# Performance work log

Measured on AMD Instinct MI355X. Metric: run time of the kernel, lower is better.

Reference implementation:

```python
"""One inference step of a 1-layer hybrid decoder trunk (Hymba-style parallel head groups).

Each layer: RMSNorm -> ONE combined input projection whose columns are split into
  [q (8 heads x 64) | k (2 kv heads x 64) | v (2 x 64) | RG-LRU x-branch (512) | RG-LRU gelu gate branch (512)]
  head group A: sliding-window (128) grouped-query attention with learned per-head sinks and ALiBi,
                computed in banded 128-query blocks (each block reads its own and the previous key block)
  head group B: Griffin recurrent branch: width-4 causal depthwise conv -> RG-LRU (lax.scan) -> * gelu(gate)
  concat [A (512) | B (512)] -> ONE output projection -> residual add
  RMSNorm -> SwiGLU FFN (hidden 2816) -> residual add
final RMSNorm.

Inputs:
  x_prompt   (BATCH, SEQ, D_MODEL)            new sequences, positions 0..SEQ-1
  x_sample   (DEC_BATCH, DEC_SEQ, D_MODEL)    new tokens at positions PAST_LEN..PAST_LEN+DEC_SEQ-1
  cache_k    (DEPTH, DEC_BATCH, WINDOW, N_KV_HEADS, HEAD_DIM)  keys of the last WINDOW past positions (oldest first)
  cache_v    (DEPTH, DEC_BATCH, WINDOW, N_KV_HEADS, HEAD_DIM)  values of the last WINDOW past positions
  state_conv (DEPTH, DEC_BATCH, CONV_W-1, LRU_W)   last 3 conv-input rows of the RG-LRU branch
  state_h    (DEPTH, DEC_BATCH, LRU_W)             RG-LRU hidden state after position PAST_LEN-1
  weights (leading DEPTH axis) and g_final (D_MODEL,)
Outputs (tuple):
  y_prompt        (BATCH, SEQ, D_MODEL)
  y_sample        (DEC_BATCH, DEC_SEQ, D_MODEL)
  new_k_prompt    (DEPTH, BATCH, WINDOW, N_KV_HEADS, HEAD_DIM)
  new_v_prompt    (DEPTH, BATCH, WINDOW, N_KV_HEADS, HEAD_DIM)
  new_conv_prompt (DEPTH, BATCH, CONV_W-1, LRU_W)
  new_h_prompt    (DEPTH, BATCH, LRU_W)
  new_k_sample    (DEPTH, DEC_BATCH, WINDOW, N_KV_HEADS, HEAD_DIM)
  new_v_sample    (DEPTH, DEC_BATCH, WINDOW, N_KV_HEADS, HEAD_DIM)
  new_conv_sample (DEPTH, DEC_BATCH, CONV_W-1, LRU_W)
  new_h_sample    (DEPTH, DEC_BATCH, LRU_W)
"""
import jax, jax.numpy as jnp
from jax import lax

D_MODEL = 1024
BATCH = 4
SEQ = 8192
DEPTH = 1
DEC_BATCH = 128
DEC_SEQ = 4

N_HEADS = 8
N_KV_HEADS = 2
HEAD_DIM = 64
GROUP = N_HEADS // N_KV_HEADS
ATTN_W = N_HEADS * HEAD_DIM
KV_W = N_KV_HEADS * HEAD_DIM
WINDOW = 128
LRU_W = D_MODEL // 2
LRU_BLOCKS = 8
LRU_BW = LRU_W // LRU_BLOCKS
CONV_W = 4
LRU_C = 8.0
MIX_W = ATTN_W + LRU_W
IN_W = ATTN_W + 2 * KV_W + 2 * LRU_W
Q_END = ATTN_W
K_END = Q_END + KV_W
V_END = K_END + KV_W
X_END = V_END + LRU_W
D_FF = -(-8 * D_MODEL // (3 * 256)) * 256
EPS = 1e-6
NEG = -1e30


def _rmsnorm(x, g):
    xf = x.astype(jnp.float32)
    y = xf * lax.rsqrt(jnp.mean(xf * xf, axis=-1, keepdims=True) + EPS) * g.astype(jnp.float32)
    return y.astype(x.dtype)


def _alibi_slopes():
    return jnp.exp2(-8.0 * jnp.arange(1, N_HEADS + 1, dtype=jnp.float32) / N_HEADS)


def _sink_attend(q, kb, vb, dist, sinks):
    s = jnp.einsum('bnqkgd,bnskd->bnkgqs', q, kb).astype(jnp.float32) * (HEAD_DIM ** -0.5)
    slopes = _alibi_slopes().reshape(N_KV_HEADS, GROUP, 1, 1)
    valid = ((dist >= 0) & (dist < WINDOW))[None, :, None, None]
    distf = dist.astype(jnp.float32)[None, :, None, None]
    s = jnp.where(valid, s - slopes * distf, NEG)
    sink = sinks.astype(jnp.float32).reshape(N_KV_HEADS, GROUP, 1, 1)
    m = jnp.maximum(jnp.max(s, axis=-1, keepdims=True), sink)
    p = jnp.exp(s - m)
    p = p / (jnp.sum(p, axis=-1, keepdims=True) + jnp.exp(sink - m))
    out = jnp.einsum('bnkgqs,bnskd->bnqkgd', p.astype(vb.dtype), vb)
    B, n, Tq = out.shape[:3]
    return out.reshape(B, n * Tq, ATTN_W)


def _attn_prompt(q, k, v, sinks):
    B, T = q.shape[:2]
    nb = T // WINDOW
    qb = q.reshape(B, nb, WINDOW, N_KV_HEADS, GROUP, HEAD_DIM)

    def band(t):
        tb = t.reshape(B, nb, WINDOW, N_KV_HEADS, HEAD_DIM)
        prev = jnp.pad(tb[:, :-1], ((0, 0), (1, 0), (0, 0), (0, 0), (0, 0)))
        return jnp.concatenate([prev, tb], axis=2)

    i = jnp.arange(WINDOW)[:, None]
    j = jnp.arange(2 * WINDOW)[None, :]
    d = WINDOW + i - j
    first = (jnp.arange(nb)[:, None, None] == 0) & (j[None] < WINDOW)
    dist = jnp.where(first, -1, d[None])
    out = _sink_attend(qb, band(k), band(v), dist, sinks)
    return out, k[:, -WINDOW:], v[:, -WINDOW:]


def _attn_sample(q, k, v, ck, cv, sinks):
    T = q.shape[1]
    kall = jnp.concatenate([ck.astype(k.dtype), k], axis=1)
    vall = jnp.concatenate([cv.astype(v.dtype), v], axis=1)
    i = jnp.arange(T)[:, None]
    j = jnp.arange(WINDOW + T)[None, :]
    dist = (WINDOW + i - j)[None]
    out = _sink_attend(q[:, None], kall[:, None], vall[:, None], dist, sinks)
    return out, kall[:, -WINDOW:], vall[:, -WINDOW:]


def _causal_conv(x, prefix, w, b):
    T = x.shape[1]
    xp = jnp.concatenate([prefix.astype(x.dtype), x], axis=1)
    out = b + w[0] * xp[:, 0:T]
    for kk in range(1, CONV_W):
        out = out + w[kk] * xp[:, kk:kk + T]
    return out, xp[:, T:]


def _block_diag(x, w, b):
    B, T = x.shape[:2]
    xr = x.reshape(B, T, LRU_BLOCKS, LRU_BW)
    return jnp.einsum('btnd,nde->btne', xr, w).reshape(B, T, LRU_W) + b


def _rg_lru(x, h0, w_a, b_a, w_i, b_i, lam):
    xf = x.astype(jnp.float32)
    r = jax.nn.sigmoid(_block_diag(x, w_a, b_a).astype(jnp.float32))
    ig = jax.nn.sigmoid(_block_diag(x, w_i, b_i).astype(jnp.float32))
    log_a = -LRU_C * r * jax.nn.softplus(-lam.astype(jnp.float32))
    a = jnp.exp(log_a)
    bterm = jnp.sqrt(-jnp.expm1(2.0 * log_a)) * (ig * xf)

    def step(h, ab):
        a_t, b_t = ab
        h = a_t * h + b_t
        return h, h

    h_last, hs = lax.scan(step, h0.astype(jnp.float32), (jnp.swapaxes(a, 0, 1), jnp.swapaxes(bterm, 0, 1)))
    return jnp.swapaxes(hs, 0, 1).astype(x.dtype), h_last


def _layer(x, mode, ck, cv, conv_prefix, h0, g_mix, w_in, b_in, attn_sinks, conv_w, conv_b,
           w_a, b_a, w_i, b_i, lam, w_out, b_out, g_ffn, w_ffn_in, w_ffn_out):
    B, T, _ = x.shape
    u = _rmsnorm(x, g_mix)
    z = u @ w_in + b_in
    q, k, v, xb, yb = jnp.split(z, [Q_END, K_END, V_END, X_END], axis=-1)
    q = q.reshape(B, T, N_KV_HEADS, GROUP, HEAD_DIM)
    k = k.reshape(B, T, N_KV_HEADS, HEAD_DIM)
    v = v.reshape(B, T, N_KV_HEADS, HEAD_DIM)
    if mode == 'prompt':
        attn, nk, nv = _attn_prompt(q, k, v, attn_sinks)
    else:
        attn, nk, nv = _attn_sample(q, k, v, ck, cv, attn_sinks)
    xc, nconv = _causal_conv(xb, conv_prefix, conv_w, conv_b)
    lru, nh = _rg_lru(xc, h0, w_a, b_a, w_i, b_i, lam)
    mix = jnp.concatenate([attn, lru * jax.nn.gelu(yb)], axis=-1)
    h = x + mix @ w_out + b_out
    gate, up = jnp.split(_rmsnorm(h, g_ffn) @ w_ffn_in, [D_FF], axis=-1)
    y = h + (jax.nn.silu(gate) * up) @ w_ffn_out
    return y, nk, nv, nconv, nh


def setup_inputs(seed: int = 0) -> dict:
    key = jax.random.key(seed)
    ks = jax.random.split(key, 23)

    def nrm(k, shape, scale):
        return jax.random.normal(k, shape, jnp.float32) * scale

    u = jax.random.uniform(ks[16], (DEPTH, LRU_W), jnp.float32, minval=0.9, maxval=0.999)
    return {
        'x_prompt': nrm(ks[0], (BATCH, SEQ, D_MODEL), 1.0),
        'x_sample': nrm(ks[1], (DEC_BATCH, DEC_SEQ, D_MODEL), 1.0),
        'cache_k': nrm(ks[2], (DEPTH, DEC_BATCH, WINDOW, N_KV_HEADS, HEAD_DIM), 1.0),
        'cache_v': nrm(ks[3], (DEPTH, DEC_BATCH, WINDOW, N_KV_HEADS, HEAD_DIM), 1.0),
        'state_conv': nrm(ks[4], (DEPTH, DEC_BATCH, CONV_W - 1, LRU_W), 1.0),
        'state_h': nrm(ks[5], (DEPTH, DEC_BATCH, LRU_W), 0.5),
        'g_mix': 1.0 + nrm(ks[6], (DEPTH, D_MODEL), 0.02),
        'w_in': nrm(ks[7], (DEPTH, D_MODEL, IN_W), D_MODEL ** -0.5),
        'b_in': nrm(ks[8], (DEPTH, IN_W), 0.02),
        'attn_sinks': nrm(ks[9], (DEPTH, N_HEADS), 0.5),
        'conv_w': nrm(ks[10], (DEPTH, CONV_W, LRU_W), CONV_W ** -0.5),
        'conv_b': nrm(ks[11], (DEPTH, LRU_W), 0.02),
        'w_a': nrm(ks[12], (DEPTH, LRU_BLOCKS, LRU_BW, LRU_BW), LRU_BW ** -0.5),
        'b_a': nrm(ks[13], (DEPTH, LRU_W), 0.02),
        'w_i': nrm(ks[14], (DEPTH, LRU_BLOCKS, LRU_BW, LRU_BW), LRU_BW ** -0.5),
        'b_i': nrm(ks[15], (DEPTH, LRU_W), 0.02),
        'lam': jnp.log(u) - jnp.log1p(-u),
        'w_out': nrm(ks[17], (DEPTH, MIX_W, D_MODEL), MIX_W ** -0.5),
        'b_out': nrm(ks[18], (DEPTH, D_MODEL), 0.02),
        'g_ffn': 1.0 + nrm(ks[19], (DEPTH, D_MODEL), 0.02),
        'w_ffn_in': nrm(ks[20], (DEPTH, D_MODEL, 2 * D_FF), D_MODEL ** -0.5),
        'w_ffn_out': nrm(ks[21], (DEPTH, D_FF, D_MODEL), D_FF ** -0.5),
        'g_final': 1.0 + nrm(ks[22], (D_MODEL,), 0.02),
    }


def reference(x_prompt, x_sample, cache_k, cache_v, state_conv, state_h, g_mix, w_in, b_in,
              attn_sinks, conv_w, conv_b, w_a, b_a, w_i, b_i, lam, w_out, b_out, g_ffn,
              w_ffn_in, w_ffn_out, g_final):
    yp, ys = x_prompt, x_sample
    pk, pv, pc, ph, sk, sv, sc, sh = [], [], [], [], [], [], [], []
    conv0 = jnp.zeros((x_prompt.shape[0], CONV_W - 1, LRU_W), x_prompt.dtype)
    h_zero = jnp.zeros((x_prompt.shape[0], LRU_W), jnp.float32)
    for l in range(DEPTH):
        lp = (g_mix[l], w_in[l], b_in[l], attn_sinks[l], conv_w[l], conv_b[l], w_a[l], b_a[l],
              w_i[l], b_i[l], lam[l], w_out[l], b_out[l], g_ffn[l], w_ffn_in[l], w_ffn_out[l])
        yp, k1, v1, c1, h1 = _layer(yp, 'prompt', None, None, conv0, h_zero, *lp)
        ys, k2, v2, c2, h2 = _layer(ys, 'sample', cache_k[l], cache_v[l], state_conv[l], state_h[l], *lp)
        pk.append(k1); pv.append(v1); pc.append(c1); ph.append(h1)
        sk.append(k2); sv.append(v2); sc.append(c2); sh.append(h2)
    y_prompt = _rmsnorm(yp, g_final)
    y_sample = _rmsnorm(ys, g_final)
    return (y_prompt, y_sample,
            jnp.stack(pk), jnp.stack(pv), jnp.stack(pc), jnp.stack(ph),
            jnp.stack(sk), jnp.stack(sv), jnp.stack(sc), jnp.stack(sh))
```

## Files before the change

### kernel.hip

```cpp
#include <hip/hip_runtime.h>
#include <hip/hip_cooperative_groups.h>
#include <cstdio>
#include <cstdint>
namespace cg = cooperative_groups;
namespace pg8 {
#define PG8_LAS __attribute__((address_space(3)))
typedef unsigned short bf16_t;
typedef short bf16x8 __attribute__((ext_vector_type(8)));
typedef float f32x4 __attribute__((ext_vector_type(4)));
typedef unsigned u32x4 __attribute__((ext_vector_type(4)));
constexpr int BM = 256, BK = 64, HALF = 128, HTB = HALF * BK * 2  , STAGE_BYTES = 8 * HTB, NXCD = 8, WGM = 8;

__host__ __device__ __forceinline__ int lds_byte(int r, int c) { const int st = (r >> 4) * 2 + (c >> 5), rr = r & 15, cc = c & 31, ob = rr * 64 + cc * 2; return st * 1024 + (ob ^ (((ob >> 9) & 1) << 5)); }
__host__ __device__ __forceinline__ void stage_rc(int b, int& R, int& C) { const int st = b / 1024, sb = b % 1024, swz = sb ^ (((sb >> 9) & 1) << 5); R = (st >> 1) * 16 + swz / 64; C = (st & 1) * 32 + (swz % 64) / 2; }
__host__ __device__ __forceinline__ int perm32(int rho) { const int n = rho >> 4, i = rho & 15; return 8 * (i >> 2) + 4 * n + (i & 3); }

struct Unit { int pm, pn; };
struct Gemm { const bf16_t* A; const bf16_t* Bt; int M, N, K; };

struct StaticOrder {
    int nM, nN, nwg, G, c;
    __host__ __device__ void init(int M, int N, int G_, int c_) { nM = M / BM; nN = N / BM; nwg = nM * nN; G = G_; c = c_; }
    __host__ __device__ bool next(int i, Unit& u) const {
        const long L = (long)i * G + c; if (L >= nwg) return false;
// ... 337 lines not shown
    }
    for (int idx = gt; idx < 2 * 128 * 3968; idx += NGT) {
        const int which = idx / (128 * 3968), r = idx % (128 * 3968), sb = r / 3968, e = r % 3968;
        const f32x4 v = *(const f32x4*)((which ? p.in[3] : p.in[2]) + (size_t)sb * 16384 + 512 + 4 * e);
        *(f32x4*)(p.out + (which ? O_VS : O_KS) + (size_t)sb * 16384 + 4 * e) = v;
    }
    const float* gm = p.in[6];
    f32x4 gv[4];
#pragma unroll
    for (int j = 0; j < 4; ++j) gv[j] = *(const f32x4*)(gm + 256 * j + 4 * lane);
    bf16* XN = (bf16*)(ws + WS_XN);
    for (int row = gw; row < MROWS; row += NGW) {
        const float* xr = row < NPROMPT ? p.in[0] + (size_t)row * 1024 : p.in[1] + (size_t)(row - NPROMPT) * 1024;
        f32x4 v[4]; float s = 0.f;
#pragma unroll
        for (int j = 0; j < 4; ++j) { v[j] = *(const f32x4*)(xr + 256 * j + 4 * lane); s += (v[j][0] * v[j][0] + v[j][1] * v[j][1]) + (v[j][2] * v[j][2] + v[j][3] * v[j][3]); }
        const float rstd = __builtin_amdgcn_rsqf(wave_sum(s) * (1.0f / 1024.0f) + EPS);
#pragma unroll
        for (int j = 0; j < 4; ++j) { const f32x4 o = v[j] * rstd * gv[j]; u32x2 w; w.x = pk2(o[0], o[1]); w.y = pk2(o[2], o[3]); *(u32x2*)(XN + (size_t)row * 1024 + 256 * j + 4 * lane) = w; }
    }
}

__device__ __forceinline__ void attn_prompt_unit(const Params& p, LAS unsigned char* lds, int unit, int tid, int wave, int lane) {
    const int kvh = unit & 1, nb = (unit >> 1) & 63, b = unit >> 7;
    const bf16* Qb = (const bf16*)(p.ws + WS_Q); const bf16* Kb = (const bf16*)(p.ws + WS_K); const bf16* Vb = (const bf16*)(p.ws + WS_V); bf16* MIX = (bf16*)(p.ws + WS_MIX);
    LAS unsigned char* Ks = lds; LAS unsigned char* Vs = lds + 36864;
    const int rowbase = b * SEQ + nb * 128;
#pragma unroll
    for (int i = 0; i < 4; ++i) {
        const int idx = tid + 512 * i, jr = idx >> 3, ck = idx & 7; const int grow = rowbase - 128 + jr;
        u32x4 kv = {0u, 0u, 0u, 0u}, vv = {0u, 0u, 0u, 0u};
        if (nb > 0 || jr >= 128) { kv = *(const u32x4*)(Kb + (size_t)grow * 128 + kvh * 64 + ck * 8); vv = *(const u32x4*)(Vb + (size_t)grow * 128 + kvh * 64 + ck * 8); }
        *(LAS u32x4*)(Ks + jr * 144 + ck * 16) = kv; *(LAS u32x4*)(Vs + jr * 192 + ck * 16) = vv;
    }
    __syncthreads();
    const int g = wave & 3, hh = kvh * 4 + g, c = lane & 31, h = lane >> 5;
    const float slope2 = exp2f(-(float)(hh + 1)) * LOG2E, sink2 = p.in[9][hh] * LOG2E;
#pragma unroll 1
    for (int ci = 0; ci < 2; ++ci) {
        const int r0 = 32 * ((wave >> 2) * 2 + ci);
        bf16x8 qf[4];
#pragma unroll
        for (int s = 0; s < 4; ++s) qf[s] = *(const bf16x8*)(Qb + (size_t)(rowbase + r0 + c) * 512 + hh * 64 + 16 * s + 8 * h);
        f32x16 S[5];
#pragma unroll
        for (int kt = 0; kt < 5; ++kt) {
#pragma unroll
            for (int r = 0; r < 16; ++r) S[kt][r] = 0.f;
#pragma unroll
            for (int s = 0; s < 4; ++s) { const bf16x8 kf = *(const LAS bf16x8*)(Ks + (r0 + 32 * kt + c) * 144 + (16 * s + 8 * h) * 2); S[kt] = __builtin_amdgcn_mfma_f32_32x32x16_bf16(kf, qf[s], S[kt], 0, 0, 0); }
        }
        float m = sink2;
        int base = 128 + c - 4 * h;
        asm volatile("" : "+v"(base));
        const float t0 = -slope2 * (float)base;
#pragma unroll
        for (int kt = 0; kt < 5; ++kt)
#pragma unroll
            for (int r = 0; r < 16; ++r) {
                const int K = 32 * kt + (r & 3) + 8 * (r >> 2);
                float sv = __builtin_fmaf(slope2, (float)K, S[kt][r] + t0);
                if (kt == 0) sv = (base - K < 128) ? sv : -1e30f;
                if (kt == 4) sv = (base - K >= 0) ? sv : -1e30f;
                S[kt][r] = sv;
            }
        if (nb == 0) {
#pragma unroll
            for (int kt = 0; kt < 5; ++kt)
#pragma unroll
                for (int r = 0; r < 16; ++r) { const int K = 32 * kt + (r & 3) + 8 * (r >> 2); if (r0 + 4 * h + K < 128) S[kt][r] = -1e30f; }
        }
#pragma unroll
        for (int kt = 0; kt < 5; ++kt)
#pragma unroll
            for (int r = 0; r < 16; ++r) m = fmaxf(m, S[kt][r]);
        m = fmaxf(m, __shfl_xor(m, 32));
        float l = 0.f;
#pragma unroll
        for (int kt = 0; kt < 5; ++kt)
#pragma unroll
            for (int r = 0; r < 16; ++r) { const float pv = __builtin_amdgcn_exp2f(S[kt][r] - m); S[kt][r] = pv; l += pv; }
        l += __shfl_xor(l, 32); l += __builtin_amdgcn_exp2f(sink2 - m);
        const float inv = 1.0f / l;
        f32x16 O0, O1;
#pragma unroll
        for (int r = 0; r < 16; ++r) { O0[r] = 0.f; O1[r] = 0.f; }
        const int vlane = ((lane & 15) >> 2) * 192 + (16 * ((lane >> 4) & 1) + 4 * (lane & 3)) * 2 + 4 * h * 192;
#pragma unroll
        for (int kt = 0; kt < 5; ++kt)
#pragma unroll
            for (int s = 0; s < 2; ++s) {
                u32x4 pw;
                pw.x = pk2(S[kt][8 * s + 0] * inv, S[kt][8 * s + 1] * inv); pw.y = pk2(S[kt][8 * s + 2] * inv, S[kt][8 * s + 3] * inv);
                pw.z = pk2(S[kt][8 * s + 4] * inv, S[kt][8 * s + 5] * inv); pw.w = pk2(S[kt][8 * s + 6] * inv, S[kt][8 * s + 7] * inv);
                const bf16x8 pa = __builtin_bit_cast(bf16x8, pw);
                const int kb = r0 + 32 * kt + 16 * s;
#pragma unroll
                for (int nt = 0; nt < 2; ++nt) {
                    const s16x4 v0 = __builtin_amdgcn_ds_read_tr16_b64_v4i16((LAS s16x4*)(Vs + kb * 192 + vlane + nt * 64));
                    const s16x4 v1 = __builtin_amdgcn_ds_read_tr16_b64_v4i16((LAS s16x4*)(Vs + (kb + 8) * 192 + vlane + nt * 64));
                    bf16x8 vb; vb[0] = v0[0]; vb[1] = v0[1]; vb[2] = v0[2]; vb[3] = v0[3]; vb[4] = v1[0]; vb[5] = v1[1]; vb[6] = v1[2]; vb[7] = v1[3];
                    if (nt == 0) O0 = __builtin_amdgcn_mfma_f32_32x32x16_bf16(pa, vb, O0, 0, 0, 0); else O1 = __builtin_amdgcn_mfma_f32_32x32x16_bf16(pa, vb, O1, 0, 0, 0);
                }
                asm volatile("" ::: "memory");
            }
#pragma unroll
        for (int r = 0; r < 16; ++r) {
            const int qrow = r0 + (r & 3) + 8 * (r >> 2) + 4 * h;
            bf16* o = MIX + (size_t)(rowbase + qrow) * 1024 + hh * 64 + c;
            o[0] = f2bf(O0[r]); o[32] = f2bf(O1[r]);
        }
    }
    __syncthreads();
}

__device__ __forceinline__ void attn_sample_unit(const Params& p, LAS unsigned char* lds, int unit, int tid, int wave, int lane) {
    const int kvh = unit & 1, sb = unit >> 1;
    const bf16* Qb = (const bf16*)(p.ws + WS_Q); bf16* MIX = (bf16*)(p.ws + WS_MIX);
    LAS float* Kf = (LAS float*)lds; LAS float* Vf = Kf + 132 * 65; LAS float* Qf = Vf + 132 * 64; LAS float* Pf = Qf + 1024;
    for (int i = 0; i < 17; ++i) {
        const int idx = tid + 512 * i;
        if (idx < 132 * 64) {
            const int j = idx >> 6, d = idx & 63; float kv, vv;
            if (j < 4) { const size_t o = ((size_t)(sb * 128 + j) * 2 + kvh) * 64 + d; kv = p.in[2][o]; vv = p.in[3][o]; }
            else { const size_t o = (size_t)(sb * 128 + j - 4) * 128 + kvh * 64 + d; kv = p.out[O_KS + o]; vv = p.out[O_VS + o]; }
            Kf[j * 65 + d] = kv; Vf[j * 64 + d] = vv;
        }
    }
#pragma unroll
    for (int i = 0; i < 2; ++i) { const int idx = tid + 512 * i, rr = idx >> 6, d = idx & 63;
        Qf[idx] = bf2f(Qb[(size_t)(NPROMPT + sb * 4 + (rr & 3)) * 512 + (kvh * 4 + (rr >> 2)) * 64 + d]); }
    __syncthreads();
#pragma unroll 1
    for (int r2 = 0; r2 < 2; ++r2) {
        const int rr = wave * 2 + r2, g = rr >> 2, it = rr & 3, hh = kvh * 4 + g;
        const float slope2 = exp2f(-(float)(hh + 1)) * LOG2E, sink2 = p.in[9][hh] * LOG2E;
        float sc[3]; float m = sink2;
#pragma unroll
        for (int kk = 0; kk < 3; ++kk) {
            const int j = lane + 64 * kk, jj = j < 132 ? j : 131; float s = 0.f;
#pragma unroll 8
            for (int d = 0; d < 64; ++d) s += Qf[rr * 64 + d] * Kf[jj * 65 + d];
            const int dist = 128 + it - j; const bool valid = (j < 132) && (dist >= 0) && (dist < 128);
            sc[kk] = valid ? s - slope2 * (float)dist : -1e30f; m = fmaxf(m, sc[kk]);
        }
        m = wave_max(m);
        float l = 0.f;
#pragma unroll
        for (int kk = 0; kk < 3; ++kk) { sc[kk] = __builtin_amdgcn_exp2f(sc[kk] - m); l += sc[kk]; }
        l = wave_sum(l) + __builtin_amdgcn_exp2f(sink2 - m);
        const float inv = 1.0f / l;
#pragma unroll
        for (int kk = 0; kk < 3; ++kk) { const int j = lane + 64 * kk; if (j < 132) Pf[wave * 136 + j] = sc[kk] * inv; }
        __syncthreads();
        float o = 0.f;
#pragma unroll 4
        for (int j = 0; j < 132; ++j) o += Pf[wave * 136 + j] * Vf[j * 64 + lane];
        MIX[(size_t)(NPROMPT + sb * 4 + it) * 1024 + hh * 64 + lane] = f2bf(o);
        __syncthreads();
    }
}

template <int MODE>
__device__ __forceinline__ void lru_unit(const Params& p, LAS unsigned char* lds, int unit, int wave, int lane) {
    const int n = wave, cp = lane & 31, th = lane >> 5, c = lane & 31, h = lane >> 5;
    LAS unsigned char* xcs = lds + wave * 9216;
    const bf16* XB = (const bf16*)(p.ws + WS_XB); const bf16* GY = (const bf16*)(p.ws + WS_GY); bf16* MIX = (bf16*)(p.ws + WS_MIX);
    const bf16* WA = (const bf16*)(p.ws + WS_WA); const bf16* WI = (const bf16*)(p.ws + WS_WI);
    float* SUMA = (float*)(p.ws + WS_SUMA); float* SUMB = (float*)(p.ws + WS_SUMB);
    const int b = unit >> 7, chunk = unit & 127;
    const int rowbase = MODE < 2 ? b * SEQ + chunk * 64 : NPROMPT + unit * 32;
    {
        const int ch2 = n * 64 + 2 * cp;
        const float* cw = p.in[10]; const float* cb = p.in[11];
        const float w0a = cw[ch2], w0b = cw[ch2 + 1], w1a = cw[512 + ch2], w1b = cw[512 + ch2 + 1], w2a = cw[1024 + ch2], w2b = cw[1024 + ch2 + 1], w3a = cw[1536 + ch2], w3b = cw[1536 + ch2 + 1];
        const float bia = cb[ch2], bib = cb[ch2 + 1];
        if (MODE < 2) {
            const int tl0 = th * 32;
            float xa[3], xb[3];
#pragma unroll
            for (int i = 0; i < 3; ++i) {
                const int tl = tl0 - 3 + i; unsigned v = 0u;
                if (chunk > 0 || tl >= 0) v = *(const unsigned*)(XB + (size_t)(rowbase + tl) * 512 + ch2);
                xa[i] = bf2f((unsigned short)(v & 0xffffu)); xb[i] = bf2f((unsigned short)(v >> 16));
            }
#pragma unroll
            for (int t = 0; t < 32; ++t) {
                const unsigned v = *(const unsigned*)(XB + (size_t)(rowbase + tl0 + t) * 512 + ch2);
                const float x3a = bf2f((unsigned short)(v & 0xffffu)), x3b = bf2f((unsigned short)(v >> 16));
                const float ya = bia + w0a * xa[0] + w1a * xa[1] + w2a * xa[2] + w3a * x3a, yb = bib + w0b * xb[0] + w1b * xb[1] + w2b * xb[2] + w3b * x3b;
                *(LAS unsigned*)(xcs + (tl0 + t) * 144 + cp * 4) = pk2(ya, yb);
                xa[0] = xa[1]; xa[1] = xa[2]; xa[2] = x3a; xb[0] = xb[1]; xb[1] = xb[2]; xb[2] = x3b;
            }
        } else {
            const float* sc = p.in[4];
#pragma unroll
            for (int q = 0; q < 4; ++q) {
                const int bi = th * 4 + q, sb = unit * 8 + bi;
                float ia[7], ib[7];
#pragma unroll
                for (int i = 0; i < 3; ++i) { ia[i] = sc[(size_t)(sb * 3 + i) * 512 + ch2]; ib[i] = sc[(size_t)(sb * 3 + i) * 512 + ch2 + 1]; }
#pragma unroll
                for (int i = 0; i < 4; ++i) { const unsigned v = *(const unsigned*)(XB + (size_t)(rowbase + bi * 4 + i) * 512 + ch2); ia[3 + i] = bf2f((unsigned short)(v & 0xffffu)); ib[3 + i] = bf2f((unsigned short)(v >> 16)); }
#pragma unroll
                for (int i = 0; i < 4; ++i) {
                    const float ya = bia + w0a * ia[i] + w1a * ia[i + 1] + w2a * ia[i + 2] + w3a * ia[i + 3], yb = bib + w0b * ib[i] + w1b * ib[i + 1] + w2b * ib[i + 2] + w3b * ib[i + 3];
                    *(LAS unsigned*)(xcs + (bi * 4 + i) * 144 + cp * 4) = pk2(ya, yb);
                }
            }
        }
    }
    float hin = 0.f;
    if (MODE == 1) {
        const float* sa = SUMA + (size_t)(b * 128) * 512 + n * 64 + lane; const float* sbp = SUMB + (size_t)(b * 128) * 512 + n * 64 + lane;
        int j = 0;
        for (; j + 8 <= chunk; j += 8) {
            float aa[8], bb[8];
#pragma unroll
            for (int q = 0; q < 8; ++q) { aa[q] = sa[(size_t)(j + q) * 512]; bb[q] = sbp[(size_t)(j + q) * 512]; }
#pragma unroll
            for (int q = 0; q < 8; ++q) hin = aa[q] * hin + bb[q];
        }
        for (; j < chunk; ++j) hin = sa[(size_t)j * 512] * hin + sbp[(size_t)j * 512];
    }
    __syncthreads();
#pragma unroll 1
    for (int et = 0; et < 2; ++et) {
        const int chl = et * 32 + c, ch = n * 64 + chl;
        const float ba = p.in[13][ch], bi_ = p.in[15][ch], lam = p.in[16][ch];
        const float sp8 = 8.0f * log1pf(__expf(-lam));
        bf16x8 wa[4], wi[4];
#pragma unroll
        for (int s = 0; s < 4; ++s) { wa[s] = *(const bf16x8*)(WA + (size_t)(n * 64 + chl) * 64 + 16 * s + 8 * h); wi[s] = *(const bf16x8*)(WI + (size_t)(n * 64 + chl) * 64 + 16 * s + 8 * h); }
        float hcar = MODE == 1 ? __shfl(hin, chl) : 0.f;
        float Atot = 1.f;
#pragma unroll 1
        for (int tt = 0; tt < (MODE == 2 ? 1 : 2); ++tt) {
            f32x16 accA, accI;
#pragma unroll
            for (int r = 0; r < 16; ++r) { accA[r] = 0.f; accI[r] = 0.f; }
#pragma unroll
            for (int s = 0; s < 4; ++s) {
                const bf16x8 af = *(const LAS bf16x8*)(xcs + (tt * 32 + c) * 144 + (16 * s + 8 * h) * 2);
                accA = __builtin_amdgcn_mfma_f32_32x32x16_bf16(af, wa[s], accA, 0, 0, 0);
                accI = __builtin_amdgcn_mfma_f32_32x32x16_bf16(af, wi[s], accI, 0, 0, 0);
            }
            float av[16], bv[16];
#pragma unroll
            for (int r = 0; r < 16; ++r) {
                const int tok = tt * 32 + (r & 3) + 8 * (r >> 2) + 4 * h;
                const float xcv = bf2f(*(const LAS unsigned short*)(xcs + tok * 144 + chl * 2));
                const float rg = fast_sigmoid(accA[r] + ba), ig = fast_sigmoid(accI[r] + bi_);
                const float a = __expf(-sp8 * rg);
                av[r] = a; bv[r] = sqrtf(fmaxf(1.0f - a * a, 0.f)) * ig * xcv;
            }
            if (MODE < 2) {
                float Ae[4], Be[4], Ao[4], Bo[4];
#pragma unroll
                for (int g = 0; g < 4; ++g) {
                    const float A = (av[4 * g] * av[4 * g + 1]) * (av[4 * g + 2] * av[4 * g + 3]);
                    const float B = ((bv[4 * g] * av[4 * g + 1] + bv[4 * g + 1]) * av[4 * g + 2] + bv[4 * g + 2]) * av[4 * g + 3] + bv[4 * g + 3];
                    const float pA = __shfl_xor(A, 32), pB = __shfl_xor(B, 32);
                    Ae[g] = h ? pA : A; Be[g] = h ? pB : B; Ao[g] = h ? A : pA; Bo[g] = h ? B : pB;
                }
                float hs[4]; float x = hcar;
#pragma unroll
                for (int g = 0; g < 4; ++g) { const float he = x; x = Ae[g] * x + Be[g]; const float ho = x; x = Ao[g] * x + Bo[g]; hs[g] = h ? ho : he; Atot *= Ae[g] * Ao[g]; }
                hcar = x;
                if (MODE == 1) {
#pragma unroll
                    for (int g = 0; g < 4; ++g) {
                        float y = hs[g];
#pragma unroll
                        for (int i = 0; i < 4; ++i) {
                            y = av[4 * g + i] * y + bv[4 * g + i];
                            const int row = rowbase + tt * 32 + 8 * g + 4 * h + i;
                            const float gy = bf2f(GY[(size_t)row * 512 + ch]);
                            MIX[(size_t)row * 1024 + 512 + ch] = f2bf(y * gy);
                        }
                    }
                }
            } else {
#pragma unroll
                for (int g = 0; g < 4; ++g) {
                    const int sb = unit * 8 + 2 * g + h;
                    float y = p.in[5][(size_t)sb * 512 + ch];
#pragma unroll
                    for (int i = 0; i < 4; ++i) {
                        y = av[4 * g + i] * y + bv[4 * g + i];
                        const int row = rowbase + 8 * g + 4 * h + i;
                        const float gy = bf2f(GY[(size_t)row * 512 + ch]);
                        MIX[(size_t)row * 1024 + 512 + ch] = f2bf(y * gy);
                    }
                    p.out[O_HS + (size_t)sb * 512 + ch] = y;
                }
            }
        }
        if (MODE == 0 && h == 0) { SUMA[(size_t)(b * 128 + chunk) * 512 + ch] = Atot; SUMB[(size_t)(b * 128 + chunk) * 512 + ch] = hcar; }
        if (MODE == 1 && chunk == 127 && h == 0) p.out[O_HP + (size_t)b * 512 + ch] = hcar;
    }
    __syncthreads();
}

__global__ void __launch_bounds__(512, 2) fwd(Params p) {
    extern __shared__ __attribute__((aligned(16))) unsigned char lds_raw[];
    LAS unsigned char* lds = (LAS unsigned char*)lds_raw;
    const int tid = threadIdx.x, lane = tid & 63, wave = __builtin_amdgcn_readfirstlane(tid >> 6);
    const int lo = p.ph_lo, hi = p.ph_hi, G = gridDim.x;
    unsigned char* ws = p.ws;
#ifdef ONLY_PH
#define IN_PH(k) ((k) == ONLY_PH)
#else
#define IN_PH(k) (lo <= (k) && (k) < hi)
#endif
#define REPS(k)
#define SEAM(k) do { if (lo <= (k) && (k) + 1 < hi) cg::this_grid().sync(); } while (0)

    if (IN_PH(0)) { p0_prologue(p, lds, tid, wave, lane); if (DUP_PH == 0) p0_prologue(p, lds, tid, wave, lane); }
    SEAM(0);
    if (IN_PH(1)) REPS(1) {
        pg8::Gemm g{(const bf16*)(ws + WS_XN), (const bf16*)(ws + WS_WIN), MROWS, IN_W, 1024}; ProbeOrder<DUP_PH == 1> S; S.init(MROWS, IN_W, G, (int)blockIdx.x);
        Epi1 E{p.in[8], (bf16*)(ws + WS_Q), (bf16*)(ws + WS_K), (bf16*)(ws + WS_V), (bf16*)(ws + WS_XB), (bf16*)(ws + WS_GY), p.out};
        pg8::gemm_phase<Epi1, ProbeOrder<DUP_PH == 1>, true, true>(lds, g, S, E);
    }
    SEAM(1);
    if (IN_PH(2)) {
#pragma unroll 1
        for (int u = blockIdx.x; u < (DUP_PH == 20 ? 1024 : 512); u += G) attn_prompt_unit(p, lds, u & 511, tid, wave, lane);
#pragma unroll 1
        for (int u = blockIdx.x; u < (DUP_PH == 21 ? 1024 : 512); u += G) lru_unit<0>(p, lds, u & 511, wave, lane);
#pragma unroll 1
        for (int u = blockIdx.x; u < (DUP_PH == 22 ? 512 : 256); u += G) attn_sample_unit(p, lds, u & 255, tid, wave, lane);
    }
    SEAM(2);
    if (IN_PH(3)) REPS(3) {
#pragma unroll 1
        for (int u = blockIdx.x; u < (DUP_PH == 3 ? 1024 : 512); u += G) lru_unit<1>(p, lds, u & 511, wave, lane);
#pragma unroll 1
        for (int u = blockIdx.x; u < 16; u += G) lru_unit<2>(p, lds, u, wave, lane);
    }
    SEAM(3);
    if (IN_PH(4)) REPS(4) {
        pg8::Gemm g{(const bf16*)(ws + WS_MIX), (const bf16*)(ws + WS_WOUT), MROWS, 1024, 1024}; ProbeOrder<DUP_PH == 4> S; S.init(MROWS, 1024, G, (int)blockIdx.x);
        Epi2 E{p.in[0], p.in[1], p.in[18], p.out, (bf16*)(ws + WS_HB), (float*)(ws + WS_SS2)};
        pg8::gemm_phase<Epi2, ProbeOrder<DUP_PH == 4>, true, true>(lds, g, S, E);
    }
    SEAM(4);
    if (IN_PH(5)) REPS(5) {
        pg8::Gemm g{(const bf16*)(ws + WS_HB), (const bf16*)(ws + WS_WFI), MROWS, 2 * D_FF, 1024}; ProbeOrder<DUP_PH == 5> S; S.init(MROWS, 2 * D_FF, G, (int)blockIdx.x);
        Epi3 E{(const float*)(ws + WS_SS2), (bf16*)(ws + WS_ACT)};
        pg8::gemm_phase<Epi3, ProbeOrder<DUP_PH == 5>, true, true>(lds, g, S, E);
    }
    SEAM(5);
    if (IN_PH(6)) {
        pg8::Gemm g{(const bf16*)(ws + WS_ACT), (const bf16*)(ws + WS_WFO), MROWS, 1024, D_FF}; ProbeOrder<DUP_PH == 6> S; S.init(MROWS, 1024, G, (int)blockIdx.x);
        Epi4 E{p.out, (const bf16*)(ws + WS_HB), (float*)(ws + WS_SS3)};
        pg8::gemm_phase<Epi4, ProbeOrder<DUP_PH == 6>, true, true>(lds, g, S, E);
    }
    SEAM(6);
    if (IN_PH(7)) {
        const float* gf = p.in[22]; const float* SS = (const float*)(ws + WS_SS3);
        f32x4 gv[4];
#pragma unroll
        for (int j = 0; j < 4; ++j) gv[j] = *(const f32x4*)(gf + 256 * j + 4 * lane);
        for (int row = blockIdx.x * 8 + wave; row < MROWS; row += G * 8) {
            const f32x4* sp = (const f32x4*)(SS + (size_t)row * 16);
            const f32x4 s0 = sp[0], s1 = sp[1], s2 = sp[2], s3 = sp[3];
            const float ss = ((s0[0] + s0[1]) + (s0[2] + s0[3])) + ((s1[0] + s1[1]) + (s1[2] + s1[3])) + ((s2[0] + s2[1]) + (s2[2] + s2[3])) + ((s3[0] + s3[1]) + (s3[2] + s3[3]));
            const float rstd = __builtin_amdgcn_rsqf(ss * (1.0f / 1024.0f) + EPS);
            float* yr = p.out + (size_t)row * 1024;
#pragma unroll
            for (int j = 0; j < 4; ++j) { f32x4* q = (f32x4*)(yr + 256 * j + 4 * lane); *q = *q * rstd * gv[j]; }
        }
    }
}

#ifndef N_LAUNCH_MODE
#define N_LAUNCH_MODE 1
#endif
extern "C" void kernel_launch(void* const* d_in, const int* in_sizes, int n_in, void* d_out, int out_size, void* d_ws, size_t ws_size, hipStream_t stream) {
    static int grid = 0;
    if (!grid) {
        if (n_in != 23 || ws_size < WS_END) { fprintf(stderr, "kernel_launch: unexpected n_in %d / ws_size %zu\n", n_in, ws_size); return; }
        int dev = 0, cus = 0, per_cu = 0;
        hipGetDevice(&dev); hipDeviceGetAttribute(&cus, hipDeviceAttributeMultiprocessorCount, dev);
        hipFuncSetAttribute((const void*)fwd, hipFuncAttributeMaxDynamicSharedMemorySize, LDS_BYTES);
        hipOccupancyMaxActiveBlocksPerMultiprocessor(&per_cu, fwd, 512, LDS_BYTES);
        if (per_cu < 1) { fprintf(stderr, "kernel_launch: occupancy query says %d blocks per CU\n", per_cu); per_cu = 1; }
        grid = cus;
    }
    Params p{};
    for (int i = 0; i < 23; ++i) p.in[i] = (const float*)d_in[i];
    p.out = (float*)d_out; p.ws = (unsigned char*)d_ws;
    if (N_LAUNCH_MODE == 1) {
        p.ph_lo = 0; p.ph_hi = 8;
        void* args[] = {&p};
        hipError_t e = hipLaunchCooperativeKernel((const void*)fwd, dim3(grid), dim3(512), args, LDS_BYTES, stream);
        if (e != hipSuccess) fprintf(stderr, "cooperative launch failed: %s (grid %d)\n", hipGetErrorString(e), grid);
    } else {
        for (int ph = 0; ph < 8; ++ph) { p.ph_lo = ph; p.ph_hi = ph + 1; hipLaunchKernelGGL(fwd, dim3(grid), dim3(512), LDS_BYTES, stream, p); }
    }
}
```

Before: 1.300 ms.

## Replace cooperative grid sync with hierarchical per-XCD atomic barrier

Adds a two-level barrier for the persistent cooperative kernel. Blocks first arrive on a per-XCD counter, and one leader per XCD then arrives on a top-level counter. This replaces cg::this_grid().sync() at every phase seam except the first, aiming to reduce cross-die atomic contention. The barrier state lives in the first 16KB of the workspace, which is zeroed with a memset each launch; this adds a launch-side memset and spin loops guarded by a timeout. It risks overlapping workspace regions if WS_* offsets start at zero.

Result: faster. 1.179 ms (-9.3%).

```diff
diff --git a/kernel.hip b/kernel.hip
--- a/kernel.hip
+++ b/kernel.hip
@@ -663,6 +663,74 @@
     __syncthreads();
 }
 
+#define XB_TMO      128
+#define XB_XCNT(j)  (256  + 64 * (j))
+#define XB_XSUB(j)  (1280 + 64 * (j))
+#define XB_XGEN(j)  (2304 + 64 * (j))
+#define XB_TOP      3328
+#define XB_TOPGEN   3392
+#define XCD_BAR_WORDS 3456
+#define XB_SPIN_CAP (1u << 18)
+
+__device__ __forceinline__ unsigned xb_ld(unsigned* p)              { return __hip_atomic_load(p, __ATOMIC_RELAXED, __HIP_MEMORY_SCOPE_AGENT); }
+__device__ __forceinline__ unsigned xb_add(unsigned* p, unsigned v) { return __hip_atomic_fetch_add(p, v, __ATOMIC_RELAXED, __HIP_MEMORY_SCOPE_AGENT); }
+__device__ __forceinline__ unsigned xb_xcc_id() { return (unsigned)__builtin_amdgcn_s_getreg((3 << 11) | 20) & 0xFu; }
+#define XB_SPIN(cond, bar) do { unsigned _sp = 0; while (cond) { __builtin_amdgcn_s_sleep(1); \
+    if ((++_sp & 255u) == 0u) { if (xb_ld(&(bar)[XB_TMO])) break; if (_sp > XB_SPIN_CAP) { atomicAdd(&(bar)[XB_TMO], 1u); break; } } } } while (0)
+
+struct XcdBarrier {
+    unsigned* bar; unsigned x;
+    volatile LAS unsigned* st;
+};
+
+__device__ __forceinline__ XcdBarrier xcd_barrier_post(unsigned* bar, volatile LAS unsigned* st) {
+    XcdBarrier b; b.bar = bar; b.x = xb_xcc_id(); b.st = st;
+    if (threadIdx.x == 0) (void)xb_add(&bar[XB_XCNT(b.x)], 1u);
+    return b;
+}
+__device__ __forceinline__ void xcd_barrier_complete(unsigned* bar, unsigned x, unsigned& nloc, unsigned& nx) {
+    const unsigned G = gridDim.x * gridDim.y * gridDim.z;
+    unsigned sum, cnt, mine, sp = 0u;
+    for (;;) {
+        sum = 0u; cnt = 0u; mine = 0u;
+#pragma unroll
+        for (unsigned j = 0; j < 16; ++j) { const unsigned c = xb_ld(&bar[XB_XCNT(j)]); sum += c; cnt += (c > 0u) ? 1u : 0u; mine = (j == x) ? c : mine; }
+        if (sum == G) break;
+        __builtin_amdgcn_s_sleep(1);
+        if ((++sp & 255u) == 0u) { if (xb_ld(&bar[XB_TMO])) break; if (sp > XB_SPIN_CAP) { atomicAdd(&bar[XB_TMO], 1u); break; } }
+    }
+    nloc = mine > 0u ? mine : 1u; nx = cnt > 0u ? cnt : 1u;
+}
+
+__device__ __forceinline__ void xcd_barrier(const XcdBarrier& b) {
+    asm volatile("s_waitcnt vmcnt(0)" ::: "memory");
+    __syncthreads();
+    if (threadIdx.x == 0) {
+        unsigned* bar = b.bar;
+        __builtin_amdgcn_s_waitcnt(0);
+        unsigned nloc = b.st[0], nx = b.st[1];
+        if (nloc == 0u) { xcd_barrier_complete(bar, b.x, nloc, nx); b.st[0] = nloc; b.st[1] = nx; }
+        const unsigned old = xb_add(&bar[XB_XSUB(b.x)], 1u);
+        const unsigned gen = old / nloc;
+        if (old + 1u == (gen + 1u) * nloc) {
+            __builtin_amdgcn_fence(__ATOMIC_RELEASE, "agent");
+            asm volatile("s_waitcnt vmcnt(0)" ::: "memory");
+            const unsigned og = xb_add(&bar[XB_TOP], 1u);
+            const unsigned tg = og / nx;
+            if (og + 1u == (tg + 1u) * nx) xb_add(&bar[XB_TOPGEN], 1u);
+            else XB_SPIN(xb_ld(&bar[XB_TOPGEN]) == tg, bar);
+            __builtin_amdgcn_fence(__ATOMIC_ACQUIRE, "agent");
+            xb_add(&bar[XB_XGEN(b.x)], 1u);
+            asm volatile("s_waitcnt vmcnt(0)" ::: "memory");
+        } else {
+            XB_SPIN(xb_ld(&bar[XB_XGEN(b.x)]) == gen, bar);
+            __builtin_amdgcn_fence(__ATOMIC_ACQUIRE, "agent");
+            asm volatile("s_waitcnt vmcnt(0)" ::: "memory");
+        }
+    }
+    __syncthreads();
+}
+
 __global__ void __launch_bounds__(512, 2) fwd(Params p) {
     extern __shared__ __attribute__((aligned(16))) unsigned char lds_raw[];
     LAS unsigned char* lds = (LAS unsigned char*)lds_raw;
@@ -675,7 +743,12 @@
 #define IN_PH(k) (lo <= (k) && (k) < hi)
 #endif
 #define REPS(k)
-#define SEAM(k) do { if (lo <= (k) && (k) + 1 < hi) cg::this_grid().sync(); } while (0)
+    volatile LAS unsigned* MISC = (volatile LAS unsigned*)(lds + 131072);
+    if (tid < 64) MISC[tid] = 0u;
+    __syncthreads();
+    XcdBarrier bar; bar.bar = (unsigned*)ws; bar.x = 0; bar.st = nullptr;
+    if (hi - lo > 1) bar = xcd_barrier_post((unsigned*)ws, MISC + 8);
+#define SEAM(k) do { if (lo <= (k) && (k) + 1 < hi) { if ((k) == 0) cg::this_grid().sync(); else xcd_barrier(bar); if (DUP_PH == 99) xcd_barrier(bar); } } while (0)
 
     if (IN_PH(0)) { p0_prologue(p, lds, tid, wave, lane); if (DUP_PH == 0) p0_prologue(p, lds, tid, wave, lane); }
     SEAM(0);
@@ -750,6 +823,7 @@
         if (per_cu < 1) { fprintf(stderr, "kernel_launch: occupancy query says %d blocks per CU\n", per_cu); per_cu = 1; }
         grid = cus;
     }
+    (void)hipMemsetAsync(d_ws, 0, 16384, stream);
     Params p{};
     for (int i = 0; i < 23; ++i) p.in[i] = (const float*)d_in[i];
     p.out = (float*)d_out; p.ws = (unsigned char*)d_ws;
```
